# Performance work log

Measured on AMD Instinct MI355X. Metric: run time of the kernel, lower is better.

Reference implementation:

```python
import math
import jax
import jax.numpy as jnp
from jax import lax
import numpy as np

D_MODEL = 1024
BATCH = 8
SEQ = 8192
DEPTH = 2

HEAD_DIM = 64
MIX_HALF = D_MODEL // 2
GLA_HEADS = MIX_HALF // HEAD_DIM
FOX_HEADS = MIX_HALF // HEAD_DIM
GLA_RANK = 16
GLA_TAU = 16.0
GLA_CHUNK = 64
FOX_BLOCK = 128
S5_GROUP_WIDTH = 16
S5_GROUPS = MIX_HALF // S5_GROUP_WIDTH
S5_STATE = 64
S5_CHUNK = 128
SGU_GROUPS = 8
SGU_GROUP_WIDTH = MIX_HALF // SGU_GROUPS
SGU_CHUNK = 128
D_FF = 4 * D_MODEL
N_EVEN = (DEPTH + 1) // 2
N_ODD = DEPTH // 2
EPS = 1e-6
EVEN_SIZES = (MIX_HALF, MIX_HALF, MIX_HALF, MIX_HALF, GLA_RANK, MIX_HALF, MIX_HALF, MIX_HALF, FOX_HEADS)
EVEN_SPLITS = tuple(int(v) for v in np.cumsum(EVEN_SIZES)[:-1])
EVEN_WIDTH = int(sum(EVEN_SIZES))
ODD_WIDTH = 3 * MIX_HALF


def _rms(x):
    x = x.astype(jnp.float32)
    return x * lax.rsqrt(jnp.mean(x * x, axis=-1, keepdims=True) + EPS)


def _gla(q, k, v, log_a):
    B, S, H, Dh = q.shape
    n = S // GLA_CHUNK

    def chunks(t):
        return t.astype(jnp.float32).reshape(B, n, GLA_CHUNK, H, Dh).transpose(1, 0, 3, 2, 4)

    q = q.astype(jnp.float32) * (Dh ** -0.5)
    mask = jnp.tril(jnp.ones((GLA_CHUNK, GLA_CHUNK), dtype=bool))

    def step(state, inp):
        qc, kc, vc, lc = inp
        bc = jnp.cumsum(lc, axis=2)
        o_inter = jnp.einsum('bhtk,bhkv->bhtv', qc * jnp.exp(bc), state)
        diff = bc[:, :, :, None, :] - bc[:, :, None, :, :]
        decay = jnp.exp(jnp.where(mask[:, :, None], diff, -jnp.inf))
        scores = jnp.einsum('bhtk,bhtsk,bhsk->bhts', qc, decay, kc)
        o = o_inter + jnp.einsum('bhts,bhsv->bhtv', scores, vc)
        b_last = bc[:, :, -1:, :]
        state = (jnp.exp(b_last[:, :, 0, :])[..., None] * state
                 + jnp.einsum('bhsk,bhsv->bhkv', kc * jnp.exp(b_last - bc), vc))
        return state, o

    state0 = jnp.zeros((B, H, Dh, Dh), jnp.float32)
    _, o = lax.scan(step, state0, (chunks(q), chunks(k), chunks(v), chunks(log_a)))
    return o.transpose(1, 0, 3, 2, 4).reshape(B, S, H, Dh)


def _fox(q, k, v, f_logit, q_gain, k_gain):
    B, S, H, Dh = q.shape
    q = (_rms(q) * q_gain).transpose(0, 2, 1, 3)
    k = (_rms(k) * k_gain).transpose(0, 2, 1, 3)
    v = v.astype(jnp.float32).transpose(0, 2, 1, 3)
    cum = jnp.cumsum(jax.nn.log_sigmoid(f_logit.astype(jnp.float32)), axis=1).transpose(0, 2, 1)
    nb = S // FOX_BLOCK
    qb = q.reshape(B, H, nb, FOX_BLOCK, Dh).transpose(2, 0, 1, 3, 4)
    cb = cum.reshape(B, H, nb, FOX_BLOCK).transpose(2, 0, 1, 3)
    pos = jnp.arange(S, dtype=jnp.int32)
    pb = pos.reshape(nb, FOX_BLOCK)
    scale = Dh ** -0.5

    def block(args):
        qi, ci, pi = args
        logits = (jnp.einsum('bhqd,bhkd->bhqk', qi, k) * scale
                  + ci[..., None] - cum[:, :, None, :])
        logits = jnp.where(pi[:, None] >= pos[None, :], logits, -jnp.inf)
        return jnp.einsum('bhqk,bhkd->bhqd', jax.nn.softmax(logits, axis=-1), v)

    out = lax.map(block, (qb, cb, pb))
    return out.transpose(1, 0, 3, 2, 4).reshape(B, S, H, Dh)


def _ssm_combine(e1, e2):
    a1r, a1i, b1r, b1i = e1
    a2r, a2i, b2r, b2i = e2
    return (a2r * a1r - a2i * a1i,
            a2r * a1i + a2i * a1r,
            a2r * b1r - a2i * b1i + b2r,
            a2r * b1i + a2i * b1r + b2i)


def _s5(u, lam_re, lam_im, log_dt, b_re, b_im, c_re, c_im, d_skip):
    B, S, _ = u.shape
    f32 = jnp.float32
    lam_re, lam_im, b_re, b_im, c_re, c_im, d_skip = (
        t.astype(f32) for t in (lam_re, lam_im, b_re, b_im, c_re, c_im, d_skip))
    dt = jnp.exp(log_dt.astype(f32))[:, None]
    mag = jnp.exp(lam_re * dt)
    ang = lam_im * dt
    abar_re = mag * jnp.cos(ang)
    abar_im = mag * jnp.sin(ang)
    den = lam_re * lam_re + lam_im * lam_im
    coef_re = ((abar_re - 1.0) * lam_re + abar_im * lam_im) / den
    coef_im = (abar_im * lam_re - (abar_re - 1.0) * lam_im) / den
    bbar_re = coef_re[..., None] * b_re - coef_im[..., None] * b_im
    bbar_im = coef_re[..., None] * b_im + coef_im[..., None] * b_re
    n = S // S5_CHUNK
    uc = u.astype(f32).reshape(B, n, S5_CHUNK, S5_GROUPS, S5_GROUP_WIDTH).transpose(1, 0, 2, 3, 4)

    def step(carry, u_chunk):
        x_re0, x_im0 = carry
        bu_re = jnp.einsum('bcgi,gpi->bcgp', u_chunk, bbar_re)
        bu_im = jnp.einsum('bcgi,gpi->bcgp', u_chunk, bbar_im)
        a_re = jnp.broadcast_to(abar_re, bu_re.shape)
        a_im = jnp.broadcast_to(abar_im, bu_re.shape)
        acc_re, acc_im, x_re, x_im = lax.associative_scan(
            _ssm_combine, (a_re, a_im, bu_re, bu_im), axis=1)
        x_re = x_re + acc_re * x_re0[:, None] - acc_im * x_im0[:, None]
        x_im = x_im + acc_re * x_im0[:, None] + acc_im * x_re0[:, None]
        y = (jnp.einsum('bcgp,gip->bcgi', x_re, c_re)
             - jnp.einsum('bcgp,gip->bcgi', x_im, c_im)
             + d_skip * u_chunk)
        return (x_re[:, -1], x_im[:, -1]), y

    zeros = jnp.zeros((B, S5_GROUPS, S5_STATE), f32)
    _, y = lax.scan(step, (zeros, zeros), uc)
    return y.transpose(1, 0, 2, 3, 4).reshape(B, S, MIX_HALF)


def _sgu(z, ln_gain, ln_bias, w_s, b_s):
    B, S, _ = z.shape
    z = jax.nn.gelu(z.astype(jnp.float32))
    u, v = z[..., :MIX_HALF], z[..., MIX_HALF:]
    mu = jnp.mean(v, axis=-1, keepdims=True)
    var = jnp.mean(jnp.square(v - mu), axis=-1, keepdims=True)
    v = (v - mu) * lax.rsqrt(var + EPS) * ln_gain + ln_bias
    n = S // SGU_CHUNK
    v = v.reshape(B, n, SGU_CHUNK, SGU_GROUPS, SGU_GROUP_WIDTH)
    mask = jnp.tril(jnp.ones((SGU_CHUNK, SGU_CHUNK), dtype=bool))
    w = jnp.where(mask[None], w_s.astype(jnp.float32), 0.0)
    mixed = jnp.einsum('gts,bnsgc->bntgc', w, v) + b_s.astype(jnp.float32).T[None, None, :, :, None]
    return u * mixed.reshape(B, S, MIX_HALF)


def _even_mixer(h, w_in, w_out, w_lr, b_lr, gla_gain, b_f, q_gain, k_gain):
    B, S, _ = h.shape
    proj = jnp.einsum('bsd,de->bse', h, w_in)
    gq, gk, gv, gg, glr, fq, fk, fv, ff = jnp.split(proj, EVEN_SPLITS, axis=-1)

    def heads(t):
        return t.reshape(B, S, -1, HEAD_DIM)

    log_a = jax.nn.log_sigmoid((jnp.einsum('bsr,re->bse', glr, w_lr) + b_lr).astype(jnp.float32)) / GLA_TAU
    o_gla = _gla(heads(gq), heads(gk), heads(gv), heads(log_a))
    o_gla = _rms(o_gla) * gla_gain * jax.nn.silu(heads(gg).astype(jnp.float32))
    o_fox = _fox(heads(fq), heads(fk), heads(fv), ff + b_f, q_gain, k_gain)
    mixed = jnp.concatenate([o_gla.reshape(B, S, -1), o_fox.reshape(B, S, -1)], axis=-1)
    return jnp.einsum('bse,ed->bsd', mixed.astype(h.dtype), w_out)


def _odd_mixer(h, w_in, w_out, lam_re, lam_im, log_dt, b_re, b_im, c_re, c_im, d_skip,
               w_glu, b_glu, ln_gain, ln_bias, w_s, b_s):
    proj = jnp.einsum('bsd,de->bse', h, w_in)
    s5_in, sgu_z = proj[..., :MIX_HALF], proj[..., MIX_HALF:]
    y = jax.nn.gelu(_s5(s5_in, lam_re, lam_im, log_dt, b_re, b_im, c_re, c_im, d_skip))
    y = y * jax.nn.sigmoid(jnp.einsum('bse,ef->bsf', y, w_glu.astype(jnp.float32)) + b_glu)
    y_sgu = _sgu(sgu_z, ln_gain, ln_bias, w_s, b_s)
    mixed = jnp.concatenate([y, y_sgu], axis=-1)
    return jnp.einsum('bse,ed->bsd', mixed.astype(h.dtype), w_out)


def setup_inputs(seed: int = 0) -> dict:
    key = jax.random.key(seed)
    ks = jax.random.split(key, 30)
    f32 = jnp.float32

    def nrm(k, shape, scale):
        return jax.random.normal(k, shape, f32) * scale

    n_idx = jnp.arange(S5_STATE, dtype=f32)
    return {
        "x": nrm(ks[0], (BATCH, SEQ, D_MODEL), 1.0),
        "c": nrm(ks[1], (BATCH, D_MODEL), 1.0),
        "ada_w": nrm(ks[2], (DEPTH, D_MODEL, 6 * D_MODEL), D_MODEL ** -0.5),
        "ada_b": nrm(ks[3], (DEPTH, 6 * D_MODEL), 0.01),
        "even_w_in": nrm(ks[4], (N_EVEN, D_MODEL, EVEN_WIDTH), D_MODEL ** -0.5),
        "even_w_out": nrm(ks[5], (N_EVEN, D_MODEL, D_MODEL), D_MODEL ** -0.5),
        "gla_w_lr": nrm(ks[6], (N_EVEN, GLA_RANK, MIX_HALF), GLA_RANK ** -0.5),
        "gla_b_lr": nrm(ks[7], (N_EVEN, MIX_HALF), 0.01),
        "gla_gain": 1.0 + nrm(ks[8], (N_EVEN, GLA_HEADS, HEAD_DIM), 0.01),
        "fox_b_f": nrm(ks[9], (N_EVEN, FOX_HEADS), 0.01),
        "fox_q_gain": 1.0 + nrm(ks[10], (N_EVEN, FOX_HEADS, HEAD_DIM), 0.01),
        "fox_k_gain": 1.0 + nrm(ks[11], (N_EVEN, FOX_HEADS, HEAD_DIM), 0.01),
        "odd_w_in": nrm(ks[12], (N_ODD, D_MODEL, ODD_WIDTH), D_MODEL ** -0.5),
        "odd_w_out": nrm(ks[13], (N_ODD, D_MODEL, D_MODEL), D_MODEL ** -0.5),
        "s5_lam_re": -0.5 + nrm(ks[14], (N_ODD, S5_GROUPS, S5_STATE), 0.01),
        "s5_lam_im": jnp.pi * n_idx + nrm(ks[15], (N_ODD, S5_GROUPS, S5_STATE), 0.01),
        "s5_log_dt": jax.random.uniform(ks[16], (N_ODD, S5_GROUPS), f32,
                                        minval=math.log(1e-3), maxval=math.log(1e-1)),
        "s5_b_re": nrm(ks[17], (N_ODD, S5_GROUPS, S5_STATE, S5_GROUP_WIDTH), (2 * S5_GROUP_WIDTH) ** -0.5),
        "s5_b_im": nrm(ks[18], (N_ODD, S5_GROUPS, S5_STATE, S5_GROUP_WIDTH), (2 * S5_GROUP_WIDTH) ** -0.5),
        "s5_c_re": nrm(ks[19], (N_ODD, S5_GROUPS, S5_GROUP_WIDTH, S5_STATE), (2 * S5_STATE) ** -0.5),
        "s5_c_im": nrm(ks[20], (N_ODD, S5_GROUPS, S5_GROUP_WIDTH, S5_STATE), (2 * S5_STATE) ** -0.5),
        "s5_d": nrm(ks[21], (N_ODD, S5_GROUPS, S5_GROUP_WIDTH), 1.0),
        "s5_w_glu": nrm(ks[22], (N_ODD, MIX_HALF, MIX_HALF), MIX_HALF ** -0.5),
        "s5_b_glu": nrm(ks[23], (N_ODD, MIX_HALF), 0.01),
        "sgu_ln_gain": 1.0 + nrm(ks[24], (N_ODD, MIX_HALF), 0.01),
        "sgu_ln_bias": nrm(ks[25], (N_ODD, MIX_HALF), 0.01),
        "sgu_w_s": nrm(ks[26], (N_ODD, SGU_GROUPS, SGU_CHUNK, SGU_CHUNK), SGU_CHUNK ** -0.5),
        "sgu_b_s": 1.0 + nrm(ks[27], (N_ODD, SGU_GROUPS, SGU_CHUNK), 0.01),
        "mlp_w1": nrm(ks[28], (DEPTH, D_MODEL, D_FF), D_MODEL ** -0.5),
        "mlp_w2": nrm(ks[29], (DEPTH, D_FF, D_MODEL), D_FF ** -0.5),
    }


def reference(x, c, ada_w, ada_b, even_w_in, even_w_out, gla_w_lr, gla_b_lr, gla_gain,
              fox_b_f, fox_q_gain, fox_k_gain, odd_w_in, odd_w_out, s5_lam_re, s5_lam_im,
# ... rest of the reference not shown
```

## Files before the change

kernel.hip:

```cpp
#include <hip/hip_runtime.h>
#include <hip/hip_cooperative_groups.h>
#include <cstdio>
namespace cg = cooperative_groups;

#define LAS __attribute__((address_space(3)))
#define GAS __attribute__((address_space(1)))
typedef unsigned short bf16_t;
typedef short bf16x8 __attribute__((ext_vector_type(8)));
typedef short bf16x4 __attribute__((ext_vector_type(4)));
typedef float f32x4 __attribute__((ext_vector_type(4)));
typedef float f32x2 __attribute__((ext_vector_type(2)));
typedef unsigned u32x4 __attribute__((ext_vector_type(4)));
typedef unsigned u32x2 __attribute__((ext_vector_type(2)));

constexpr int T = 65536, SEQ = 8192, D = 1024, FFD = 4096;
constexpr int LD0 = 3840, LD1 = 1536;
constexpr int C_GQ = 0, C_GK = 512, C_GV = 1024, C_GG = 1536, C_FQ = 2048, C_FK = 2560, C_FV = 3072, C_LR = 3584, C_FF = 3600;
constexpr float EPS = 1e-6f;
constexpr size_t MiB = 1u << 20;
constexpr size_t WS_CTL = 0, WS_WIN0 = 2 * MiB, WS_WOUT0 = 10 * MiB, WS_W1_0 = 12 * MiB, WS_W2_0 = 20 * MiB, WS_WIN1 = 28 * MiB, WS_WOUT1 = 31 * MiB,
                 WS_WGLU = 33 * MiB, WS_W1_1 = 34 * MiB, WS_W2_1 = 42 * MiB, WS_WSB = 50 * MiB, WS_MOD = 51 * MiB, WS_S5P = 52 * MiB, WS_CUM = 53 * MiB,
                 WS_H = 64 * MiB, WS_MIX = 192 * MiB, WS_BIG = 320 * MiB, WS_END = 832 * MiB;
constexpr size_t WS_PRM = 56 * MiB;
constexpr int PR_WLR = 0, PR_BLR = 8192, PR_GGAIN = 8704, PR_BF = 9216, PR_QG = 9280, PR_KG = 9792, PR_S5D = 10304, PR_BGLU = 10816, PR_LNG = 11328, PR_LNB = 11840, PR_BS = 12352;
constexpr size_t S5_ABAR = 0, S5_BB = 16384, S5_CM = 16384 + 131072;
constexpr int LDS_BYTES = 147456;
constexpr int NT = 512;

struct Args { const float* in[30]; float* out; unsigned char* ws; };

typedef __bf16 bf16x2_t __attribute__((ext_vector_type(2)));
__device__ __forceinline__ unsigned pkbf(float lo, float hi) { f32x2 v = {lo, hi}; bf16x2_t b = __builtin_convertvector(v, bf16x2_t); return __builtin_bit_cast(unsigned, b); }
__device__ __forceinline__ float bflo(unsigned w) { return __uint_as_float(w << 16); }
__device__ __forceinline__ float bfhi(unsigned w) { return __uint_as_float(w & 0xffff0000u); }
__device__ __forceinline__ void unpack8(u32x4 w, float* f) { f[0] = bflo(w.x); f[1] = bfhi(w.x); f[2] = bflo(w.y); f[3] = bfhi(w.y); f[4] = bflo(w.z); f[5] = bfhi(w.z); f[6] = bflo(w.w); f[7] = bfhi(w.w); }
__device__ __forceinline__ float sigmoidf_(float x) { return 1.0f / (1.0f + __expf(-x)); }
__device__ __forceinline__ float siluf_(float x) { return x * sigmoidf_(x); }
__device__ __forceinline__ float gelu_tanh(float x) { const float u = 1.5957691216057308f * (x + 0.044715f * x * x * x); return x * sigmoidf_(u); }
__device__ __forceinline__ float logsig(float x) { return fminf(x, 0.f) - __logf(1.0f + __expf(-fabsf(x))); }
__device__ __forceinline__ int otid() { int t = threadIdx.x; asm volatile("" : "+v"(t)); return t; }
#define LDS_WAIT() asm volatile("s_waitcnt lgkmcnt(0)" ::: "memory")
#define BAR_LDS() do { asm volatile("s_waitcnt lgkmcnt(0)" ::: "memory"); __builtin_amdgcn_s_barrier(); asm volatile("" ::: "memory"); } while (0)
#define MFMA16(a, b, c) __builtin_amdgcn_mfma_f32_16x16x32_bf16((a), (b), (c), 0, 0, 0)
__device__ __forceinline__ bf16x8 as_bf16x8(u32x4 v) { return __builtin_bit_cast(bf16x8, v); }

namespace pg8 {
constexpr int BM = 256, BK = 64, HALF = 128, HTB = HALF * BK * 2, STAGE_BYTES = 8 * HTB, NXCD = 8, WGM = 8;
__device__ __forceinline__ int lds_byte(int r, int c) { const int st = (r >> 4) * 2 + (c >> 5), rr = r & 15, cc = c & 31, ob = rr * 64 + cc * 2; return st * 1024 + (ob ^ (((ob >> 9) & 1) << 5)); }
__device__ __forceinline__ void stage_rc(int b, int& R, int& C) { const int st = b / 1024, sb = b % 1024, swz = sb ^ (((sb >> 9) & 1) << 5); R = (st >> 1) * 16 + swz / 64; C = (st & 1) * 32 + (swz % 64) / 2; }
__device__ __forceinline__ int perm32(int rho) { const int n = rho >> 4, i = rho & 15; return 8 * (i >> 2) + 4 * n + (i & 3); }
struct Unit { int pm, pn; };
struct Gemm { const bf16_t* A; const bf16_t* Bt; int M, N, K; };
struct StaticOrder {
    int nM, nN, nwg, G, c;
    __device__ void init(int M, int N, int G_, int c_) { nM = M / BM; nN = N / BM; nwg = nM * nN; G = G_; c = c_; }
    __device__ bool next(int i, Unit& u) const {
        const long L = (long)i * G + c; if (L >= nwg) return false;
        int wgid = (int)L; { const int q = nwg / NXCD, r = nwg % NXCD, xcd = wgid % NXCD, off = wgid / NXCD; wgid = (xcd < r ? xcd * (q + 1) : r * (q + 1) + (xcd - r) * q) + off; }
        const int nig = WGM * nN, gid = wgid / nig, fm = gid * WGM, gsz = (nM - fm) < WGM ? (nM - fm) : WGM;
        u.pm = fm + ((wgid % nig) % gsz); u.pn = (wgid % nig) / gsz; return true;
    }
};

struct Epi {
    int mode; bf16_t* O; int ldc; const float* base; float* out; const float* gate; const bf16_t* Y; const float* bias;
    __device__ __forceinline__ void operator()(const f32x4 (&acc)[2][2][4][2], const Unit& u, int wr, int wc, int fr, int fq) const {
        if (mode == 4) {
            const int row0 = u.pm * BM + wr * 64 + fr, col0 = u.pn * BM + wc * 32 + 4 * fq;
            const GAS float* gp = (const GAS float*)gate + (size_t)((u.pm * BM) >> 13) * 6144 + col0;
#pragma unroll
            for (int ai = 0; ai < 2; ++ai)
#pragma unroll
                for (int m = 0; m < 4; ++m) { const size_t off = (size_t)(row0 + ai * HALF + m * 16) * D + col0;
#pragma unroll
                    for (int bj = 0; bj < 2; ++bj)
#pragma unroll
                        for (int n = 0; n < 2; ++n) { const f32x4 gv = *(const GAS f32x4*)(gp + bj * HALF + n * 16); const f32x4 bs = *(const GAS f32x4*)((const GAS float*)base + off + bj * HALF + n * 16); *(GAS f32x4*)((GAS float*)out + off + bj * HALF + n * 16) = bs + gv * acc[ai][bj][m][n]; }
                    asm volatile("" ::: "memory"); }
        } else if (mode == 3) {
            const int row0 = u.pm * BM + wr * 64 + fr, col0 = u.pn * BM + wc * 32 + 8 * fq;
#pragma unroll
            for (int bj = 0; bj < 2; ++bj) {
                const f32x4 b0 = *(const GAS f32x4*)((const GAS float*)bias + col0 + bj * HALF), b1 = *(const GAS f32x4*)((const GAS float*)bias + col0 + bj * HALF + 4);
#pragma unroll
                for (int ai = 0; ai < 2; ++ai)
#pragma unroll
                    for (int m = 0; m < 4; ++m) { const size_t row = (size_t)(row0 + ai * HALF + m * 16);
                        const u32x4 yw = *(const GAS u32x4*)((const GAS bf16_t*)Y + row * 512 + col0 + bj * HALF); float y[8]; unpack8(yw, y);
                        const f32x4 v0 = acc[ai][bj][m][0] + b0, v1 = acc[ai][bj][m][1] + b1; float o[8];
#pragma unroll
                        for (int j = 0; j < 4; ++j) { o[j] = y[j] * sigmoidf_(v0[j]); o[4 + j] = y[4 + j] * sigmoidf_(v1[j]); }
                        u32x4 w; w.x = pkbf(o[0], o[1]); w.y = pkbf(o[2], o[3]); w.z = pkbf(o[4], o[5]); w.w = pkbf(o[6], o[7]);
                        *(GAS u32x4*)((GAS bf16_t*)O + row * D + col0 + bj * HALF) = w; asm volatile("" ::: "memory"); } }
        } else {
            const int row0 = u.pm * BM + wr * 64 + fr, col0 = u.pn * BM + wc * 32 + 8 * fq;
            const bool act2 = (mode == 2) && (u.pn >= 2);
#pragma unroll
            for (int ai = 0; ai < 2; ++ai)
#pragma unroll
                for (int m = 0; m < 4; ++m) { GAS bf16_t* rowp = (GAS bf16_t*)O + (size_t)(row0 + ai * HALF + m * 16) * ldc + col0;
#pragma unroll
                    for (int bj = 0; bj < 2; ++bj) { f32x4 v0 = acc[ai][bj][m][0], v1 = acc[ai][bj][m][1];
                        if (mode == 1) {
#pragma unroll
                            for (int j = 0; j < 4; ++j) { const float a0 = fmaxf(v0[j], 0.f), a1 = fmaxf(v1[j], 0.f); v0[j] = a0 * a0; v1[j] = a1 * a1; } }
                        if (act2) {
#pragma unroll
                            for (int j = 0; j < 4; ++j) { v0[j] = gelu_tanh(v0[j]); v1[j] = gelu_tanh(v1[j]); } }
                        u32x4 w; w.x = pkbf(v0[0], v0[1]); w.y = pkbf(v0[2], v0[3]); w.z = pkbf(v1[0], v1[1]); w.w = pkbf(v1[2], v1[3]);
                        *(GAS u32x4*)(rowp + bj * HALF) = w; }
                    asm volatile("" ::: "memory"); }
        }
    }
};

__device__ __forceinline__ void gemm_phase(LAS unsigned char* lds, const Gemm g, const StaticOrder& S, const Epi& E) {

    const int tid = otid(), wid = __builtin_amdgcn_readfirstlane(tid >> 6), lane = tid & 63, wr = wid >> 2, wc = wid & 3, fr = lane & 15, fq = lane >> 4;
    const int K = g.K, nt = K / BK;
    unsigned voffA[2], voffB[2];
#pragma unroll
    for (int i = 0; i < 2; ++i) { int R, C; stage_rc(tid * 16 + i * 8192, R, C); const int Rb = (E.mode != 4) ? ((R & ~31) + perm32(R & 31)) : R;
        voffA[i] = (unsigned)(R * K + C) * 2u; voffB[i] = (unsigned)(Rb * K + C) * 2u; }
    const size_t kstep = (size_t)(BK * 2);
    const size_t hstep = (size_t)HALF * K * 2;
    const size_t tstep = 2 * hstep;
    const unsigned ldsw = (unsigned)wid * 1024u;
    const int aoff = lds_byte(wr * 64 + fr, fq * 8), boff = lds_byte(wc * 32 + fr, fq * 8);
#define PG8_SA(b, h) (((b) * 2 + (h)) * HTB)
#define PG8_SB(b, h) ((4 + (b) * 2 + (h)) * HTB)
#define PG8_STAGE(bufoff, gbase, voff) do { _Pragma("unroll") for (int _i = 0; _i < 2; ++_i) \
        __builtin_amdgcn_global_load_lds((const unsigned*)((const char*)(gbase) + (voff)[_i]), (LAS unsigned*)(lds + (bufoff) + ldsw + _i * 8192), 16, 0, 0); } while (0)
#define PG8_LDA(dst, b, h) do { _Pragma("unroll") for (int m = 0; m < 4; ++m) _Pragma("unroll") for (int k = 0; k < 2; ++k) dst[m][k] = *(const LAS bf16x8*)(lds + PG8_SA(b, h) + aoff + m * 2048 + k * 1024); } while (0)
#define PG8_LDB(dst, b, h) do { _Pragma("unroll") for (int n = 0; n < 2; ++n) _Pragma("unroll") for (int k = 0; k < 2; ++k) dst[n][k] = *(const LAS bf16x8*)(lds + PG8_SB(b, h) + boff + n * 2048 + k * 1024); } while (0)
#define PG8_MMA(ai, bj, At, Bt) do { __builtin_amdgcn_s_setprio(1); _Pragma("unroll") for (int m = 0; m < 4; ++m) _Pragma("unroll") for (int n = 0; n < 2; ++n) _Pragma("unroll") for (int k = 0; k < 2; ++k) \
        acc[ai][bj][m][n] = __builtin_amdgcn_mfma_f32_16x16x32_bf16(Bt[n][k], At[m][k], acc[ai][bj][m][n], 0, 0, 0); __builtin_amdgcn_s_setprio(0); } while (0)
#define PG8_WAIT_V(n) asm volatile("s_waitcnt vmcnt(" #n ")" ::: "memory")
#define PG8_WAIT_L(n) asm volatile("s_waitcnt lgkmcnt(" #n ")" ::: "memory")
#define PG8_BAR __builtin_amdgcn_s_barrier()
#define PG8_SCHED __builtin_amdgcn_sched_barrier(0)
    Unit cur, nxt; int ui = 0;
    if (!S.next(0, cur)) return;
    f32x4 acc[2][2][4][2];
#pragma unroll
    for (int a = 0; a < 2; ++a)
#pragma unroll
        for (int b = 0; b < 2; ++b)
#pragma unroll
            for (int m = 0; m < 4; ++m)
#pragma unroll
                for (int n = 0; n < 2; ++n) acc[a][b][m][n] = (f32x4){0.f, 0.f, 0.f, 0.f};
    bf16x8 At[4][2], B0[2][2], B1[2][2];
    const char* cA = (const char*)g.A + (size_t)cur.pm * tstep; const char* cB = (const char*)g.Bt + (size_t)cur.pn * tstep;
    PG8_STAGE(PG8_SB(0, 0), cB, voffB); PG8_STAGE(PG8_SA(0, 0), cA, voffA); PG8_STAGE(PG8_SB(0, 1), cB + hstep, voffB); PG8_STAGE(PG8_SA(0, 1), cA + hstep, voffA);
    if (wr == 1) PG8_BAR;
    PG8_WAIT_V(4); PG8_BAR;
    PG8_STAGE(PG8_SB(1, 0), cB + kstep, voffB); PG8_STAGE(PG8_SA(1, 0), cA + kstep, voffA); PG8_STAGE(PG8_SB(1, 1), cB + hstep + kstep, voffB);
    PG8_WAIT_V(6); PG8_BAR;
    for (;;) {
        const bool has_next = S.next(ui + 1, nxt);
        const char* nA = has_next ? (const char*)g.A + (size_t)nxt.pm * tstep : cA; const char* nB = has_next ? (const char*)g.Bt + (size_t)nxt.pn * tstep : cB;
        for (int t = 0; t < nt; t += 2) {
            const bool last = (t == nt - 2);
            const char* a1 = cA + (size_t)(t + 1) * kstep;
            const char* a2 = last ? nA : cA + (size_t)(t + 2) * kstep; const char* b2 = last ? nB : cB + (size_t)(t + 2) * kstep;
            const char* a3 = a2 + kstep; const char* b3 = b2 + kstep;
            PG8_LDB(B0, 0, 0); PG8_SCHED; PG8_LDA(At, 0, 0); PG8_STAGE(PG8_SA(1, 1), a1 + hstep, voffA);
            PG8_WAIT_L(8); PG8_BAR; PG8_WAIT_L(0); PG8_MMA(0, 0, At, B0); PG8_BAR; PG8_SCHED;
            PG8_LDB(B1, 0, 1); PG8_STAGE(PG8_SB(0, 0), b2, voffB);
            PG8_BAR; PG8_WAIT_L(0); PG8_MMA(0, 1, At, B1); PG8_BAR;
            PG8_LDA(At, 0, 1); PG8_STAGE(PG8_SA(0, 0), a2, voffA);
            PG8_BAR; PG8_WAIT_L(0); PG8_MMA(1, 0, At, B0); PG8_BAR; PG8_SCHED;
            PG8_STAGE(PG8_SB(0, 1), b2 + hstep, voffB);
            PG8_WAIT_V(6); PG8_BAR; PG8_MMA(1, 1, At, B1); PG8_BAR;
            PG8_LDB(B0, 1, 0); PG8_SCHED; PG8_LDA(At, 1, 0); PG8_STAGE(PG8_SA(0, 1), a2 + hstep, voffA);
            PG8_WAIT_L(8); PG8_BAR; PG8_WAIT_L(0); PG8_MMA(0, 0, At, B0); PG8_BAR; PG8_SCHED;
// ... 132 lines not shown
        const GAS f32x4* xr = (const GAS f32x4*)(x + (size_t)m * D) + lane;
        const GAS float* mp = (const GAS float*)mod + (size_t)(m >> 13) * 6144;
        f32x4 v[4]; float s = 0.f;
#pragma unroll
        for (int j = 0; j < 4; ++j) { v[j] = xr[64 * j]; s += (v[j].x * v[j].x + v[j].y * v[j].y) + (v[j].z * v[j].z + v[j].w * v[j].w); }
#pragma unroll
        for (int o = 1; o < 64; o <<= 1) s += __shfl_xor(s, o);
        const float r = rsqrtf(s * (1.0f / D) + EPS);
        GAS u32x2* o8 = (GAS u32x2*)(H + (size_t)m * D) + lane;
#pragma unroll
        for (int j = 0; j < 4; ++j) { const f32x4 sc = *((const GAS f32x4*)(mp + off_sc) + lane + 64 * j), sh = *((const GAS f32x4*)(mp + off_sh) + lane + 64 * j);
            const f32x4 y = v[j] * r * (sc + 1.0f) + sh; u32x2 w; w.x = pkbf(y.x, y.y); w.y = pkbf(y.z, y.w); o8[64 * j] = w; }
    }
}

__device__ __forceinline__ void cum_phase(unsigned char* ws, LAS unsigned char* lds) {
    if (blockIdx.x >= 8) return;
    const int b = blockIdx.x, tid = otid(), lane = tid & 63, wave = tid >> 6;
    const bf16_t* P0 = (const bf16_t*)(ws + WS_BIG); float* cum = (float*)(ws + WS_CUM);
    LAS float* wt = (LAS float*)lds;
    float bf[8];
#pragma unroll
    for (int h = 0; h < 8; ++h) bf[h] = ((const float*)(ws + WS_PRM))[PR_BF + h];
    float run[8];
#pragma unroll
    for (int h = 0; h < 8; ++h) run[h] = 0.f;
    const size_t m0 = (size_t)b * SEQ + 16 * tid;
    for (int i = 0; i < 16; ++i) { const u32x4 w = *(const u32x4*)(P0 + (m0 + i) * LD0 + C_FF); float f[8]; unpack8(w, f);
#pragma unroll
        for (int h = 0; h < 8; ++h) run[h] += logsig(f[h] + bf[h]); }
// ... 204 lines not shown
                    u32x4 vw; vw.x = va.x; vw.y = va.y; vw.z = vb.x; vw.w = vb.y; oacc[di] = MFMA16(as_bf16x8(vw), pf, oacc[di]); } }
        }
        BAR_LDS();
        if (!cont) break;
        j = jn;
    }
    float l = lpart; l += __shfl_xor(l, 16); l += __shfl_xor(l, 32);
    const float inv = 1.0f / l;
#pragma unroll
    for (int di = 0; di < 4; ++di) { u32x2 ow; ow.x = pkbf(oacc[di][0] * inv, oacc[di][1] * inv); ow.y = pkbf(oacc[di][2] * inv, oacc[di][3] * inv);
        *(GAS u32x2*)(MIX + m * D + 512 + 64 * h + 16 * di + 4 * q) = ow; }
}

__device__ __forceinline__ void s5_item(unsigned char* ws, LAS unsigned char* lds, int b, int g) {
    const int tid = otid(), lane = tid & 63, w = __builtin_amdgcn_readfirstlane(tid >> 6), c = lane & 15, q = lane >> 4;
    const GAS bf16_t* P1 = (const GAS bf16_t*)(ws + WS_BIG); GAS bf16_t* YS = (GAS bf16_t*)(ws + WS_H);
    const GAS float* abar = (const GAS float*)(ws + WS_S5P + S5_ABAR); const GAS bf16_t* Bb = (const GAS bf16_t*)(ws + WS_S5P + S5_BB); const GAS bf16_t* Cm = (const GAS bf16_t*)(ws + WS_S5P + S5_CM);
    LAS float* bu = (LAS float*)(lds + w * 12800); LAS bf16_t* xs = (LAS bf16_t*)(lds + w * 12800 + 8448); LAS float* E = (LAS float*)(lds + 102400);
    const float ar = abar[(g * 64 + lane) * 2], ai = abar[(g * 64 + lane) * 2 + 1];
    float pr = ar, pi = ai;
#pragma unroll
    for (int i = 0; i < 10; ++i) { const float nr = pr * pr - pi * pi, ni = 2.0f * pr * pi; pr = nr; pi = ni; }
    bf16x8 bfr[8], cfr[4];
    const bf16x8 zero8 = (bf16x8){0, 0, 0, 0, 0, 0, 0, 0};
#pragma unroll
    for (int pt = 0; pt < 8; ++pt) bfr[pt] = (q < 2) ? *(const GAS bf16x8*)(Bb + ((size_t)(g * 128 + 16 * pt + c)) * 16 + 8 * q) : zero8;
#pragma unroll
    for (int kk = 0; kk < 4; ++kk) cfr[kk] = *(const GAS bf16x8*)(Cm + (size_t)(g * 16 + c) * 128 + 32 * kk + 8 * q);
    float dsk[4];
#pragma unroll
    for (int j = 0; j < 4; ++j) dsk[j] = ((const GAS float*)(ws + WS_PRM))[PR_S5D + g * 16 + 4 * q + j];
// ... 86 lines not shown
    }
    __syncthreads();
}
#define GSYNC(k) grid_bar((unsigned*)(a.ws + WS_CTL) + 128, (unsigned)(k))
__global__ void __launch_bounds__(NT, 2) mega_fwd(Args a) {
    extern __shared__ __attribute__((aligned(16))) unsigned char lds_raw[];
    LAS unsigned char* lds = (LAS unsigned char*)lds_raw;
    cg::grid_group grid = cg::this_grid();
    LAS int* slot = (LAS int*)(lds + LDS_BYTES - 64);
    grid.sync();
#ifndef NO_P0
    p0_prologue(a, lds);
#endif
    GSYNC(0);
    unsigned char* const ws0 = a.ws; const float* const x00 = a.in[0]; float* const xout0 = a.out;
#ifndef LAST_PH
#define LAST_PH 16
#endif
    for (int ph = 1; ph <= LAST_PH; ++ph) {
        unsigned char* ws = ws0; const float* x0 = x00; float* xout = xout0;
        asm volatile("" : "+s"(ws), "+s"(x0), "+s"(xout));

        const float* mod = (const float*)(ws + WS_MOD);
        bf16_t* H = (bf16_t*)(ws + WS_H); bf16_t* MIX = (bf16_t*)(ws + WS_MIX); bf16_t* BIG = (bf16_t*)(ws + WS_BIG);
        unsigned* ctl = (unsigned*)(ws + WS_CTL);
        const int layer = ph >= 9;
        const float* modl = mod + (size_t)layer * 8 * 6144;
        const float* xin = (layer == 0) ? x0 : xout;
#ifndef REPEAT_PH
#define REPEAT_PH -1
#endif
        for (int rep = 0; rep < ((ph == REPEAT_PH) ? 2 : 1); ++rep) {
        pg8::Gemm g{nullptr, nullptr, T, 0, 0}; pg8::Epi E{0, nullptr, 0, nullptr, nullptr, nullptr, nullptr, nullptr};
        switch (ph) {
#ifndef NO_NORM
        case 1: case 9: norm_phase(xin, modl, 0, 1024, H); break;
        case 6: case 14: norm_phase(xout, modl, 3072, 4096, H); break;
#endif
#ifndef NO_CUM
        case 3: cum_phase(ws, lds); break;
#endif
        case 4:
            for (;;) { const int it = q_next(ctl + 256 * rep, slot); if (it >= 64 + 4096) break;

#ifndef NO_GLA
                if (it < 64) gla_item(ws, lds, it >> 3, it & 7);
#endif
#ifndef NO_FOX
                if (it >= 64) { const int f = it - 64; fox_item(ws, lds, f >> 9, (f >> 6) & 7, f & 63); }
#endif
 }
            break;
        case 11:
            for (;;) { const int it = q_next(ctl + 64 + 256 * rep, slot); if (it >= 256 + 512) break;

#ifndef NO_S5
                if (it < 256) s5_item(ws, lds, it >> 5, it & 31);
#endif
#ifndef NO_SGU
                if (it >= 256) { const int f = it - 256; sgu_item(ws, lds, f >> 6, f & 63); }
#endif
 }
            break;
        case 2: g.A = H; g.Bt = (const bf16_t*)(ws + WS_WIN0); g.N = LD0; g.K = D; E.mode = 0; E.O = BIG; E.ldc = LD0; break;
        case 5: g.A = MIX; g.Bt = (const bf16_t*)(ws + WS_WOUT0); g.N = D; g.K = D; E.mode = 4; E.base = xin; E.out = xout; E.gate = modl + 2048; break;
        case 7: g.A = H; g.Bt = (const bf16_t*)(ws + WS_W1_0); g.N = FFD; g.K = D; E.mode = 1; E.O = BIG; E.ldc = FFD; break;
        case 8: g.A = BIG; g.Bt = (const bf16_t*)(ws + WS_W2_0); g.N = D; g.K = FFD; E.mode = 4; E.base = xout; E.out = xout; E.gate = modl + 5120; break;
        case 10: g.A = H; g.Bt = (const bf16_t*)(ws + WS_WIN1); g.N = LD1; g.K = D; E.mode = 2; E.O = BIG; E.ldc = LD1; break;
        case 12: g.A = H; g.Bt = (const bf16_t*)(ws + WS_WGLU); g.N = 512; g.K = 512; E.mode = 3; E.O = MIX; E.Y = H; E.bias = (const float*)(ws + WS_PRM) + PR_BGLU; break;
        case 13: g.A = MIX; g.Bt = (const bf16_t*)(ws + WS_WOUT1); g.N = D; g.K = D; E.mode = 4; E.base = xout; E.out = xout; E.gate = modl + 2048; break;
        case 15: g.A = H; g.Bt = (const bf16_t*)(ws + WS_W1_1); g.N = FFD; g.K = D; E.mode = 1; E.O = BIG; E.ldc = FFD; break;
        case 16: g.A = BIG; g.Bt = (const bf16_t*)(ws + WS_W2_1); g.N = D; g.K = FFD; E.mode = 4; E.base = xout; E.out = xout; E.gate = modl + 5120; break;
        default: break;
        }
#ifndef NO_GEMM
        if (g.K != 0) { pg8::StaticOrder S; S.init(T, g.N, gridDim.x, blockIdx.x); pg8::gemm_phase(lds, g, S, E); }
#endif
        }
        if (ph != LAST_PH) GSYNC(ph);
    }
}

extern "C" void kernel_launch(void* const* d_in, const int* in_sizes, int n_in, void* d_out, int out_size, void* d_ws, size_t ws_size, hipStream_t stream) {
    static int grid = 0;
    if (grid == 0) {
        if (n_in != 30 || out_size != T * D || ws_size < WS_END) { fprintf(stderr, "kernel_launch: unexpected shapes (n_in %d out %d ws %zu)\n", n_in, out_size, ws_size); grid = -1; return; }
        int dev = 0, cus = 0, per_cu = 0;
        hipGetDevice(&dev); hipDeviceGetAttribute(&cus, hipDeviceAttributeMultiprocessorCount, dev);
        hipFuncSetAttribute((const void*)mega_fwd, hipFuncAttributeMaxDynamicSharedMemorySize, LDS_BYTES);
        hipOccupancyMaxActiveBlocksPerMultiprocessor(&per_cu, (const void*)mega_fwd, NT, LDS_BYTES);
        if (per_cu < 1) { fprintf(stderr, "kernel_launch: occupancy query says %d blocks/CU\n", per_cu); per_cu = 1; }
        grid = cus * 1;
        (void)hipGetLastError();
    }
// ... 10 lines not shown
```

Baseline: 5.127 ms.

## Fold adaLN norm into GEMM epilogues with per-batch pre-scaled weights

Removes the standalone norm phases (6, 9, 14) and their grid syncs. The residual GEMM epilogues now keep the residual stream in bf16 and write per-row partial sums of squares. A new prep phase pre-multiplies the following weights by (1+scale) per batch and precomputes the shift·W bias, so the next GEMM can apply rsqrt and the shift in its epilogue. This cuts full-tensor norm passes and barriers, but adds per-batch weight copies, extra workspace and bf16 rounding of the intermediate residual.

```diff
diff --git a/kernel.hip b/kernel.hip
--- a/kernel.hip
+++ b/kernel.hip
@@ -20,8 +20,8 @@
 constexpr size_t MiB = 1u << 20;
 constexpr size_t WS_CTL = 0, WS_WIN0 = 2 * MiB, WS_WOUT0 = 10 * MiB, WS_W1_0 = 12 * MiB, WS_W2_0 = 20 * MiB, WS_WIN1 = 28 * MiB, WS_WOUT1 = 31 * MiB,
                  WS_WGLU = 33 * MiB, WS_W1_1 = 34 * MiB, WS_W2_1 = 42 * MiB, WS_WSB = 50 * MiB, WS_MOD = 51 * MiB, WS_S5P = 52 * MiB, WS_CUM = 53 * MiB,
-                 WS_H = 64 * MiB, WS_MIX = 192 * MiB, WS_BIG = 320 * MiB, WS_END = 832 * MiB;
-constexpr size_t WS_PRM = 56 * MiB;
+                 WS_H = 64 * MiB, WS_MIX = 192 * MiB, WS_BIG = 320 * MiB, WS_WB0 = 832 * MiB, WS_WB1 = 896 * MiB, WS_WB2 = 920 * MiB, WS_END = 984 * MiB;
+constexpr size_t WS_PRM = 56 * MiB, WS_ROWSS = 57 * MiB  , WS_SHW = 61 * MiB  , WS_YS5 = WS_BIG + 256 * MiB;
 constexpr int PR_WLR = 0, PR_BLR = 8192, PR_GGAIN = 8704, PR_BF = 9216, PR_QG = 9280, PR_KG = 9792, PR_S5D = 10304, PR_BGLU = 10816, PR_LNG = 11328, PR_LNB = 11840, PR_BS = 12352;
 constexpr size_t S5_ABAR = 0, S5_BB = 16384, S5_CM = 16384 + 131072;
 constexpr int LDS_BYTES = 147456;
@@ -50,7 +50,7 @@
 __device__ __forceinline__ void stage_rc(int b, int& R, int& C) { const int st = b / 1024, sb = b % 1024, swz = sb ^ (((sb >> 9) & 1) << 5); R = (st >> 1) * 16 + swz / 64; C = (st & 1) * 32 + (swz % 64) / 2; }
 __device__ __forceinline__ int perm32(int rho) { const int n = rho >> 4, i = rho & 15; return 8 * (i >> 2) + 4 * n + (i & 3); }
 struct Unit { int pm, pn; };
-struct Gemm { const bf16_t* A; const bf16_t* Bt; int M, N, K; };
+struct Gemm { const bf16_t* A; const bf16_t* Bt; int M, N, K; size_t bbatch; };
 struct StaticOrder {
     int nM, nN, nwg, G, c;
     __device__ void init(int M, int N, int G_, int c_) { nM = M / BM; nN = N / BM; nwg = nM * nN; G = G_; c = c_; }
@@ -63,45 +63,95 @@
 };
 
 struct Epi {
-    int mode; bf16_t* O; int ldc; const float* base; float* out; const float* gate; const bf16_t* Y; const float* bias;
+    int mode, sub; GAS bf16_t* O; int ldc; const GAS float* base32; GAS float* out32; const GAS float* gate; const GAS bf16_t* Y; const GAS float* bias; GAS float* rowss; const GAS float* shw; int ldsh;
     __device__ __forceinline__ void operator()(const f32x4 (&acc)[2][2][4][2], const Unit& u, int wr, int wc, int fr, int fq) const {
-        if (mode == 4) {
-            const int row0 = u.pm * BM + wr * 64 + fr, col0 = u.pn * BM + wc * 32 + 4 * fq;
-            const GAS float* gp = (const GAS float*)gate + (size_t)((u.pm * BM) >> 13) * 6144 + col0;
-#pragma unroll
-            for (int ai = 0; ai < 2; ++ai)
-#pragma unroll
-                for (int m = 0; m < 4; ++m) { const size_t off = (size_t)(row0 + ai * HALF + m * 16) * D + col0;
-#pragma unroll
-                    for (int bj = 0; bj < 2; ++bj)
-#pragma unroll
-                        for (int n = 0; n < 2; ++n) { const f32x4 gv = *(const GAS f32x4*)(gp + bj * HALF + n * 16); const f32x4 bs = *(const GAS f32x4*)((const GAS float*)base + off + bj * HALF + n * 16); *(GAS f32x4*)((GAS float*)out + off + bj * HALF + n * 16) = bs + gv * acc[ai][bj][m][n]; }
+        const int row0 = u.pm * BM + wr * 64 + fr, col0 = u.pn * BM + wc * 32 + 8 * fq, bidx = (u.pm * BM) >> 13;
+        if (mode >= 6) {
+            const GAS float* gp = gate + (size_t)bidx * 6144 + col0;
+            f32x4 gg[2][2];
+#pragma unroll
+            for (int bj = 0; bj < 2; ++bj) { gg[bj][0] = *(const GAS f32x4*)(gp + bj * HALF); gg[bj][1] = *(const GAS f32x4*)(gp + bj * HALF + 4); }
+            if (mode == 6) {
+#pragma unroll
+                for (int ai = 0; ai < 2; ++ai)
+#pragma unroll
+                    for (int mh = 0; mh < 2; ++mh) { f32x4 bb[2][2][2];
+#pragma unroll
+                        for (int ml = 0; ml < 2; ++ml) { const size_t off = (size_t)(row0 + ai * HALF + (2 * mh + ml) * 16) * D + col0;
+#pragma unroll
+                            for (int bj = 0; bj < 2; ++bj) { bb[ml][bj][0] = *(const GAS f32x4*)(base32 + off + bj * HALF); bb[ml][bj][1] = *(const GAS f32x4*)(base32 + off + bj * HALF + 4); } }
+#pragma unroll
+                        for (int ml = 0; ml < 2; ++ml) { const int m = 2 * mh + ml; const size_t row = (size_t)(row0 + ai * HALF + m * 16), off = row * D + col0; float ss = 0.f;
+#pragma unroll
+                            for (int bj = 0; bj < 2; ++bj) { const f32x4 x0 = bb[ml][bj][0] + gg[bj][0] * acc[ai][bj][m][0], x1 = bb[ml][bj][1] + gg[bj][1] * acc[ai][bj][m][1];
+                                ss += (x0[0] * x0[0] + x0[1] * x0[1]) + (x0[2] * x0[2] + x0[3] * x0[3]) + (x1[0] * x1[0] + x1[1] * x1[1]) + (x1[2] * x1[2] + x1[3] * x1[3]);
+                                u32x4 w; w.x = pkbf(x0[0], x0[1]); w.y = pkbf(x0[2], x0[3]); w.z = pkbf(x1[0], x1[1]); w.w = pkbf(x1[2], x1[3]); *(GAS u32x4*)(O + off + bj * HALF) = w; }
+                            ss += __shfl_xor(ss, 16); ss += __shfl_xor(ss, 32); if (fq == 0) rowss[row * 16 + u.pn * 4 + wc] = ss; }
+                        asm volatile("" ::: "memory"); }
+            } else {
+#pragma unroll
+                for (int ai = 0; ai < 2; ++ai) { u32x4 bw[4][2];
+#pragma unroll
+                    for (int m = 0; m < 4; ++m) { const size_t off = (size_t)(row0 + ai * HALF + m * 16) * D + col0;
+#pragma unroll
+                        for (int bj = 0; bj < 2; ++bj) bw[m][bj] = *(const GAS u32x4*)(O + off + bj * HALF); }
+#pragma unroll
+                    for (int m = 0; m < 4; ++m) { const size_t row = (size_t)(row0 + ai * HALF + m * 16), off = row * D + col0; float ss = 0.f;
+#pragma unroll
+                        for (int bj = 0; bj < 2; ++bj) { const u32x4 t = bw[m][bj];
+                            const f32x4 b0 = (f32x4){bflo(t.x), bfhi(t.x), bflo(t.y), bfhi(t.y)}, b1 = (f32x4){bflo(t.z), bfhi(t.z), bflo(t.w), bfhi(t.w)};
+                            const f32x4 x0 = b0 + gg[bj][0] * acc[ai][bj][m][0], x1 = b1 + gg[bj][1] * acc[ai][bj][m][1];
+                            if (mode == 8) { *(GAS f32x4*)(out32 + off + bj * HALF) = x0; *(GAS f32x4*)(out32 + off + bj * HALF + 4) = x1; }
+                            else { ss += (x0[0] * x0[0] + x0[1] * x0[1]) + (x0[2] * x0[2] + x0[3] * x0[3]) + (x1[0] * x1[0] + x1[1] * x1[1]) + (x1[2] * x1[2] + x1[3] * x1[3]);
+                                u32x4 w; w.x = pkbf(x0[0], x0[1]); w.y = pkbf(x0[2], x0[3]); w.z = pkbf(x1[0], x1[1]); w.w = pkbf(x1[2], x1[3]); *(GAS u32x4*)(O + off + bj * HALF) = w; } }
+                        if (mode != 8) { ss += __shfl_xor(ss, 16); ss += __shfl_xor(ss, 32); if (fq == 0) rowss[row * 16 + u.pn * 4 + wc] = ss; } }
                     asm volatile("" ::: "memory"); }
+            }
         } else if (mode == 3) {
-            const int row0 = u.pm * BM + wr * 64 + fr, col0 = u.pn * BM + wc * 32 + 8 * fq;
 #pragma unroll
             for (int bj = 0; bj < 2; ++bj) {
-                const f32x4 b0 = *(const GAS f32x4*)((const GAS float*)bias + col0 + bj * HALF), b1 = *(const GAS f32x4*)((const GAS float*)bias + col0 + bj * HALF + 4);
+                const f32x4 b0 = *(const GAS f32x4*)(bias + col0 + bj * HALF), b1 = *(const GAS f32x4*)(bias + col0 + bj * HALF + 4);
 #pragma unroll
                 for (int ai = 0; ai < 2; ++ai)
 #pragma unroll
                     for (int m = 0; m < 4; ++m) { const size_t row = (size_t)(row0 + ai * HALF + m * 16);
-                        const u32x4 yw = *(const GAS u32x4*)((const GAS bf16_t*)Y + row * 512 + col0 + bj * HALF); float y[8]; unpack8(yw, y);
+                        const u32x4 yw = *(const GAS u32x4*)(Y + row * 512 + col0 + bj * HALF); float y[8]; unpack8(yw, y);
                         const f32x4 v0 = acc[ai][bj][m][0] + b0, v1 = acc[ai][bj][m][1] + b1; float o[8];
 #pragma unroll
                         for (int j = 0; j < 4; ++j) { o[j] = y[j] * sigmoidf_(v0[j]); o[4 + j] = y[4 + j] * sigmoidf_(v1[j]); }
                         u32x4 w; w.x = pkbf(o[0], o[1]); w.y = pkbf(o[2], o[3]); w.z = pkbf(o[4], o[5]); w.w = pkbf(o[6], o[7]);
-                        *(GAS u32x4*)((GAS bf16_t*)O + row * D + col0 + bj * HALF) = w; asm volatile("" ::: "memory"); } }
+                        *(GAS u32x4*)(O + row * D + col0 + bj * HALF) = w; asm volatile("" ::: "memory"); } }
         } else {
-            const int row0 = u.pm * BM + wr * 64 + fr, col0 = u.pn * BM + wc * 32 + 8 * fq;
-            const bool act2 = (mode == 2) && (u.pn >= 2);
+            const bool act2 = (sub == 2) && (u.pn >= 2);
+            float rr[8]; f32x4 sb[2][2];
+#pragma unroll
+            for (int j = 0; j < 8; ++j) rr[j] = 1.0f;
+#pragma unroll
+            for (int bj = 0; bj < 2; ++bj) { sb[bj][0] = (f32x4){0.f, 0.f, 0.f, 0.f}; sb[bj][1] = sb[bj][0]; }
+            if (mode == 5) {
+                const int lane = fq * 16 + fr; float slot[2];
+                f32x4 pp[2][4];
+#pragma unroll
+                for (int h = 0; h < 2; ++h) { const int li = lane + 64 * h, am = li >> 4; const size_t row = (size_t)(u.pm * BM + (am >> 2) * HALF + wr * 64 + (am & 3) * 16 + (li & 15));
+                    const GAS f32x4* rp = (const GAS f32x4*)(rowss + row * 16);
+#pragma unroll
+                    for (int k = 0; k < 4; ++k) pp[h][k] = rp[k]; }
+                const GAS float* sp = shw + (size_t)bidx * ldsh + col0;
+#pragma unroll
+                for (int bj = 0; bj < 2; ++bj) { sb[bj][0] = *(const GAS f32x4*)(sp + bj * HALF); sb[bj][1] = *(const GAS f32x4*)(sp + bj * HALF + 4); }
+#pragma unroll
+                for (int h = 0; h < 2; ++h) { const f32x4 s = (pp[h][0] + pp[h][1]) + (pp[h][2] + pp[h][3]); slot[h] = rsqrtf(((s[0] + s[1]) + (s[2] + s[3])) * (1.0f / D) + EPS); }
+#pragma unroll
+                for (int j = 0; j < 8; ++j) rr[j] = __shfl(slot[j >> 2], (j & 3) * 16 + fr);
+            }
 #pragma unroll
             for (int ai = 0; ai < 2; ++ai)
 #pragma unroll
-                for (int m = 0; m < 4; ++m) { GAS bf16_t* rowp = (GAS bf16_t*)O + (size_t)(row0 + ai * HALF + m * 16) * ldc + col0;
+                for (int m = 0; m < 4; ++m) { const size_t row = (size_t)(row0 + ai * HALF + m * 16); GAS bf16_t* rowp = O + row * ldc + col0; const float r = rr[ai * 4 + m];
 #pragma unroll
                     for (int bj = 0; bj < 2; ++bj) { f32x4 v0 = acc[ai][bj][m][0], v1 = acc[ai][bj][m][1];
-                        if (mode == 1) {
+                        if (mode == 5) { v0 = v0 * r + sb[bj][0]; v1 = v1 * r + sb[bj][1]; }
+                        if (sub == 1) {
 #pragma unroll
                             for (int j = 0; j < 4; ++j) { const float a0 = fmaxf(v0[j], 0.f), a1 = fmaxf(v1[j], 0.f); v0[j] = a0 * a0; v1[j] = a1 * a1; } }
                         if (act2) {
@@ -120,7 +170,7 @@
     const int K = g.K, nt = K / BK;
     unsigned voffA[2], voffB[2];
 #pragma unroll
-    for (int i = 0; i < 2; ++i) { int R, C; stage_rc(tid * 16 + i * 8192, R, C); const int Rb = (E.mode != 4) ? ((R & ~31) + perm32(R & 31)) : R;
+    for (int i = 0; i < 2; ++i) { int R, C; stage_rc(tid * 16 + i * 8192, R, C); const int Rb = (R & ~31) + perm32(R & 31);
         voffA[i] = (unsigned)(R * K + C) * 2u; voffB[i] = (unsigned)(Rb * K + C) * 2u; }
     const size_t kstep = (size_t)(BK * 2);
     const size_t hstep = (size_t)HALF * K * 2;
@@ -151,7 +201,7 @@
 #pragma unroll
                 for (int n = 0; n < 2; ++n) acc[a][b][m][n] = (f32x4){0.f, 0.f, 0.f, 0.f};
     bf16x8 At[4][2], B0[2][2], B1[2][2];
-    const char* cA = (const char*)g.A + (size_t)cur.pm * tstep; const char* cB = (const char*)g.Bt + (size_t)cur.pn * tstep;
+    const char* cA = (const char*)g.A + (size_t)cur.pm * tstep; const char* cB = (const char*)g.Bt + (size_t)cur.pn * tstep + (size_t)(cur.pm >> 5) * g.bbatch;
     PG8_STAGE(PG8_SB(0, 0), cB, voffB); PG8_STAGE(PG8_SA(0, 0), cA, voffA); PG8_STAGE(PG8_SB(0, 1), cB + hstep, voffB); PG8_STAGE(PG8_SA(0, 1), cA + hstep, voffA);
     if (wr == 1) PG8_BAR;
     PG8_WAIT_V(4); PG8_BAR;
@@ -159,7 +209,7 @@
     PG8_WAIT_V(6); PG8_BAR;
     for (;;) {
         const bool has_next = S.next(ui + 1, nxt);
-        const char* nA = has_next ? (const char*)g.A + (size_t)nxt.pm * tstep : cA; const char* nB = has_next ? (const char*)g.Bt + (size_t)nxt.pn * tstep : cB;
+        const char* nA = has_next ? (const char*)g.A + (size_t)nxt.pm * tstep : cA; const char* nB = has_next ? (const char*)g.Bt + (size_t)nxt.pn * tstep + (size_t)(nxt.pm >> 5) * g.bbatch : cB;
         for (int t = 0; t < nt; t += 2) {
             const bool last = (t == nt - 2);
             const char* a1 = cA + (size_t)(t + 1) * kstep;
@@ -322,6 +372,36 @@
     }
 }
 
+__device__ __forceinline__ void prep_phase(unsigned char* ws, LAS unsigned char* lds) {
+    const int tid = otid(), lane = tid & 63, wave = tid >> 6;
+    const GAS float* mod = (const GAS float*)(ws + WS_MOD);
+    LAS float* sc = (LAS float*)lds; LAS float* sh = (LAS float*)(lds + 32768);
+    for (int site = 0; site < 3; ++site) {
+        const int N = (site == 1) ? LD1 : FFD, layer = site ? 1 : 0, osc = (site == 1) ? 1024 : 4096, osh = (site == 1) ? 0 : 3072;
+        const GAS bf16_t* Wt = (const GAS bf16_t*)(ws + (site == 0 ? WS_W1_0 : site == 1 ? WS_WIN1 : WS_W1_1));
+        GAS bf16_t* WB = (GAS bf16_t*)(ws + (site == 0 ? WS_WB0 : site == 1 ? WS_WB1 : WS_WB2));
+        GAS float* shw = (GAS float*)(ws + WS_SHW) + (size_t)site * 8 * 4096;
+        __syncthreads();
+        for (int i = tid; i < 8192; i += NT) { const int b = i >> 10, k = i & 1023; const GAS float* mp = mod + (size_t)(layer * 8 + b) * 6144; sc[i] = 1.0f + mp[osc + k]; sh[i] = mp[osh + k]; }
+        __syncthreads();
+        for (int n = blockIdx.x * 8 + wave; n < N; n += gridDim.x * 8) {
+            const u32x4 w0 = *(const GAS u32x4*)(Wt + (size_t)n * D + 16 * lane), w1 = *(const GAS u32x4*)(Wt + (size_t)n * D + 16 * lane + 8);
+            float wv[16]; unpack8(w0, wv); unpack8(w1, wv + 8);
+#pragma unroll 1
+            for (int b = 0; b < 8; ++b) { float o[16]; float dot = 0.f;
+#pragma unroll
+                for (int i4 = 0; i4 < 4; ++i4) { const f32x4 s4 = *(const LAS f32x4*)(sc + b * 1024 + 16 * lane + 4 * i4), h4 = *(const LAS f32x4*)(sh + b * 1024 + 16 * lane + 4 * i4);
+#pragma unroll
+                    for (int j = 0; j < 4; ++j) { o[4 * i4 + j] = wv[4 * i4 + j] * s4[j]; dot += wv[4 * i4 + j] * h4[j]; } }
+                u32x4 p0, p1; p0.x = pkbf(o[0], o[1]); p0.y = pkbf(o[2], o[3]); p0.z = pkbf(o[4], o[5]); p0.w = pkbf(o[6], o[7]); p1.x = pkbf(o[8], o[9]); p1.y = pkbf(o[10], o[11]); p1.z = pkbf(o[12], o[13]); p1.w = pkbf(o[14], o[15]);
+                GAS bf16_t* dst = WB + ((size_t)b * N + n) * D + 16 * lane; *(GAS u32x4*)dst = p0; *(GAS u32x4*)(dst + 8) = p1;
+#pragma unroll
+                for (int o2 = 1; o2 < 64; o2 <<= 1) dot += __shfl_xor(dot, o2);
+                if (lane == 0) shw[(size_t)b * N + n] = dot; }
+        }
+    }
+}
+
 __device__ __forceinline__ void cum_phase(unsigned char* ws, LAS unsigned char* lds) {
     if (blockIdx.x >= 8) return;
     const int b = blockIdx.x, tid = otid(), lane = tid & 63, wave = tid >> 6;
@@ -556,7 +636,7 @@
 
 __device__ __forceinline__ void s5_item(unsigned char* ws, LAS unsigned char* lds, int b, int g) {
     const int tid = otid(), lane = tid & 63, w = __builtin_amdgcn_readfirstlane(tid >> 6), c = lane & 15, q = lane >> 4;
-    const GAS bf16_t* P1 = (const GAS bf16_t*)(ws + WS_BIG); GAS bf16_t* YS = (GAS bf16_t*)(ws + WS_H);
+    const GAS bf16_t* P1 = (const GAS bf16_t*)(ws + WS_BIG); GAS bf16_t* YS = (GAS bf16_t*)(ws + WS_YS5);
     const GAS float* abar = (const GAS float*)(ws + WS_S5P + S5_ABAR); const GAS bf16_t* Bb = (const GAS bf16_t*)(ws + WS_S5P + S5_BB); const GAS bf16_t* Cm = (const GAS bf16_t*)(ws + WS_S5P + S5_CM);
     LAS float* bu = (LAS float*)(lds + w * 12800); LAS bf16_t* xs = (LAS bf16_t*)(lds + w * 12800 + 8448); LAS float* E = (LAS float*)(lds + 102400);
     const float ar = abar[(g * 64 + lane) * 2], ai = abar[(g * 64 + lane) * 2 + 1];
@@ -673,10 +753,9 @@
 #endif
     GSYNC(0);
     unsigned char* const ws0 = a.ws; const float* const x00 = a.in[0]; float* const xout0 = a.out;
-#ifndef LAST_PH
-#define LAST_PH 16
-#endif
-    for (int ph = 1; ph <= LAST_PH; ++ph) {
+    unsigned kb = 1;
+    for (int ph = 1; ph <= 16; ++ph) {
+        if (ph == 6 || ph == 9 || ph == 14) continue;
         unsigned char* ws = ws0; const float* x0 = x00; float* xout = xout0;
         asm volatile("" : "+s"(ws), "+s"(x0), "+s"(xout));
 
@@ -684,59 +763,33 @@
         bf16_t* H = (bf16_t*)(ws + WS_H); bf16_t* MIX = (bf16_t*)(ws + WS_MIX); bf16_t* BIG = (bf16_t*)(ws + WS_BIG);
         unsigned* ctl = (unsigned*)(ws + WS_CTL);
         const int layer = ph >= 9;
-        const float* modl = mod + (size_t)layer * 8 * 6144;
-        const float* xin = (layer == 0) ? x0 : xout;
-#ifndef REPEAT_PH
-#define REPEAT_PH -1
-#endif
-        for (int rep = 0; rep < ((ph == REPEAT_PH) ? 2 : 1); ++rep) {
-        pg8::Gemm g{nullptr, nullptr, T, 0, 0}; pg8::Epi E{0, nullptr, 0, nullptr, nullptr, nullptr, nullptr, nullptr};
+        const GAS float* modl = (const GAS float*)mod + (size_t)layer * 8 * 6144;
+        GAS float* rowss = (GAS float*)(ws + WS_ROWSS); const GAS float* shw = (const GAS float*)(ws + WS_SHW);
+        pg8::Gemm g{nullptr, nullptr, T, 0, 0, 0}; pg8::Epi E{0, 0, nullptr, 0, nullptr, nullptr, nullptr, nullptr, nullptr, nullptr, nullptr, 0};
         switch (ph) {
-#ifndef NO_NORM
-        case 1: case 9: norm_phase(xin, modl, 0, 1024, H); break;
-        case 6: case 14: norm_phase(xout, modl, 3072, 4096, H); break;
-#endif
-#ifndef NO_CUM
+        case 1: norm_phase(x0, mod, 0, 1024, H); prep_phase(ws, lds); break;
         case 3: cum_phase(ws, lds); break;
-#endif
         case 4:
-            for (;;) { const int it = q_next(ctl + 256 * rep, slot); if (it >= 64 + 4096) break;
-
-#ifndef NO_GLA
-                if (it < 64) gla_item(ws, lds, it >> 3, it & 7);
-#endif
-#ifndef NO_FOX
-                if (it >= 64) { const int f = it - 64; fox_item(ws, lds, f >> 9, (f >> 6) & 7, f & 63); }
-#endif
- }
+            for (;;) { const int it = q_next(ctl, slot); if (it >= 64 + 4096) break;
+                if (it < 64) gla_item(ws, lds, it >> 3, it & 7); else { const int f = it - 64; fox_item(ws, lds, f >> 9, (f >> 6) & 7, f & 63); } }
             break;
         case 11:
-            for (;;) { const int it = q_next(ctl + 64 + 256 * rep, slot); if (it >= 256 + 512) break;
-
-#ifndef NO_S5
-                if (it < 256) s5_item(ws, lds, it >> 5, it & 31);
-#endif
-#ifndef NO_SGU
-                if (it >= 256) { const int f = it - 256; sgu_item(ws, lds, f >> 6, f & 63); }
-#endif
- }
+            for (;;) { const int it = q_next(ctl + 64, slot); if (it >= 256 + 512) break;
+                if (it < 256) s5_item(ws, lds, it >> 5, it & 31); else { const int f = it - 256; sgu_item(ws, lds, f >> 6, f & 63); } }
             break;
-        case 2: g.A = H; g.Bt = (const bf16_t*)(ws + WS_WIN0); g.N = LD0; g.K = D; E.mode = 0; E.O = BIG; E.ldc = LD0; break;
-        case 5: g.A = MIX; g.Bt = (const bf16_t*)(ws + WS_WOUT0); g.N = D; g.K = D; E.mode = 4; E.base = xin; E.out = xout; E.gate = modl + 2048; break;
-        case 7: g.A = H; g.Bt = (const bf16_t*)(ws + WS_W1_0); g.N = FFD; g.K = D; E.mode = 1; E.O = BIG; E.ldc = FFD; break;
-        case 8: g.A = BIG; g.Bt = (const bf16_t*)(ws + WS_W2_0); g.N = D; g.K = FFD; E.mode = 4; E.base = xout; E.out = xout; E.gate = modl + 5120; break;
-        case 10: g.A = H; g.Bt = (const bf16_t*)(ws + WS_WIN1); g.N = LD1; g.K = D; E.mode = 2; E.O = BIG; E.ldc = LD1; break;
-        case 12: g.A = H; g.Bt = (const bf16_t*)(ws + WS_WGLU); g.N = 512; g.K = 512; E.mode = 3; E.O = MIX; E.Y = H; E.bias = (const float*)(ws + WS_PRM) + PR_BGLU; break;
-        case 13: g.A = MIX; g.Bt = (const bf16_t*)(ws + WS_WOUT1); g.N = D; g.K = D; E.mode = 4; E.base = xout; E.out = xout; E.gate = modl + 2048; break;
-        case 15: g.A = H; g.Bt = (const bf16_t*)(ws + WS_W1_1); g.N = FFD; g.K = D; E.mode = 1; E.O = BIG; E.ldc = FFD; break;
-        case 16: g.A = BIG; g.Bt = (const bf16_t*)(ws + WS_W2_1); g.N = D; g.K = FFD; E.mode = 4; E.base = xout; E.out = xout; E.gate = modl + 5120; break;
+        case 2: g.A = H; g.Bt = (const bf16_t*)(ws + WS_WIN0); g.N = LD0; g.K = D; E.mode = 0; E.O = (GAS bf16_t*)BIG; E.ldc = LD0; break;
+        case 5: g.A = MIX; g.Bt = (const bf16_t*)(ws + WS_WOUT0); g.N = D; g.K = D; E.mode = 6; E.O = (GAS bf16_t*)H; E.base32 = (const GAS float*)x0; E.gate = modl + 2048; E.rowss = rowss; break;
+        case 7: g.A = H; g.Bt = (const bf16_t*)(ws + WS_WB0); g.bbatch = (size_t)FFD * D * 2; g.N = FFD; g.K = D; E.mode = 5; E.sub = 1; E.O = (GAS bf16_t*)BIG; E.ldc = FFD; E.rowss = rowss; E.shw = shw; E.ldsh = FFD; break;
+        case 8: g.A = BIG; g.Bt = (const bf16_t*)(ws + WS_W2_0); g.N = D; g.K = FFD; E.mode = 7; E.O = (GAS bf16_t*)H; E.gate = modl + 5120; E.rowss = rowss; break;
+        case 10: g.A = H; g.Bt = (const bf16_t*)(ws + WS_WB1); g.bbatch = (size_t)LD1 * D * 2; g.N = LD1; g.K = D; E.mode = 5; E.sub = 2; E.O = (GAS bf16_t*)BIG; E.ldc = LD1; E.rowss = rowss; E.shw = shw + 8 * 4096; E.ldsh = LD1; break;
+        case 12: g.A = (const bf16_t*)(ws + WS_YS5); g.Bt = (const bf16_t*)(ws + WS_WGLU); g.N = 512; g.K = 512; E.mode = 3; E.O = (GAS bf16_t*)MIX; E.Y = (const GAS bf16_t*)(ws + WS_YS5); E.bias = (const GAS float*)(ws + WS_PRM) + PR_BGLU; break;
+        case 13: g.A = MIX; g.Bt = (const bf16_t*)(ws + WS_WOUT1); g.N = D; g.K = D; E.mode = 7; E.O = (GAS bf16_t*)H; E.gate = modl + 2048; E.rowss = rowss; break;
+        case 15: g.A = H; g.Bt = (const bf16_t*)(ws + WS_WB2); g.bbatch = (size_t)FFD * D * 2; g.N = FFD; g.K = D; E.mode = 5; E.sub = 1; E.O = (GAS bf16_t*)BIG; E.ldc = FFD; E.rowss = rowss; E.shw = shw + 16 * 4096; E.ldsh = FFD; break;
+        case 16: g.A = BIG; g.Bt = (const bf16_t*)(ws + WS_W2_1); g.N = D; g.K = FFD; E.mode = 8; E.O = (GAS bf16_t*)H; E.out32 = (GAS float*)xout; E.gate = modl + 5120; break;
         default: break;
         }
-#ifndef NO_GEMM
         if (g.K != 0) { pg8::StaticOrder S; S.init(T, g.N, gridDim.x, blockIdx.x); pg8::gemm_phase(lds, g, S, E); }
-#endif
-        }
-        if (ph != LAST_PH) GSYNC(ph);
+        if (ph != 16) { GSYNC(kb); ++kb; }
     }
 }
 
```

Result: faster. 4.788 ms (-6.6%).
